# Optimization experiments

Measured on AMD Instinct MI355X. Metric: run time of the kernel, lower is better.

## Reference

```python
import math
import jax, jax.numpy as jnp
from jax import lax
import numpy as np

D_MODEL = 1024
BATCH = 4
SEQ = 8192
DEPTH = 2
DEC_BATCH = 16
DEC_SEQ = 4096

HEAD_DIM = 64
GW = D_MODEL // 4
N_HEADS = GW // HEAD_DIM
MLA_Q_RANK = D_MODEL // 4
MLA_KV_RANK = D_MODEL // 8
MLA_NOPE_DIM = HEAD_DIM
MLA_ROPE_DIM = HEAD_DIM // 2
MLA_V_DIM = HEAD_DIM
ROPE_BASE = 10000.0
ATTN_BLOCK = 128
GRID_W = 64
NA_KH_MAX = 8
NA_KW = 16
NA_QROWS = 2
NA_QCOL = 16
NA_KCOL = 32
HG_CHUNK = 32
RW_W_RANK = 64
RW_A_RANK = 64
RW_G_RANK = 128
RW_DECAY_SCALE = math.exp(-0.5)
RW_GN_EPS = 64e-5
N_EXPERTS = 16
D_EXPERT = 512
CAPACITY = 2
D_PLE = 256
ALPHA = (2 * DEPTH) ** 0.25
BETA = (8 * DEPTH) ** -0.25
A_COLS = MLA_Q_RANK + MLA_KV_RANK + MLA_ROPE_DIM
B_COLS = 3 * GW
C_COLS = 5 * GW
D_COLS = 3 * GW + 2 * RW_W_RANK + 2 * RW_A_RANK + RW_G_RANK
D_IN = A_COLS + B_COLS + C_COLS + D_COLS
F32 = jnp.float32


def _split(z, widths):
    return jnp.split(z, np.cumsum(widths)[:-1].tolist(), axis=-1)


def _rmsnorm(x, g, eps=1e-6):
    xf = x.astype(F32)
    y = xf * lax.rsqrt(jnp.mean(xf * xf, axis=-1, keepdims=True) + eps)
    return (y * g.astype(F32)).astype(x.dtype)


def _layernorm(x, g, b, eps=1e-5):
    xf = x.astype(F32)
    mu = jnp.mean(xf, axis=-1, keepdims=True)
    var = jnp.mean(jnp.square(xf - mu), axis=-1, keepdims=True)
    return ((xf - mu) * lax.rsqrt(var + eps) * g.astype(F32) + b.astype(F32)).astype(x.dtype)


def _rope(x, cos, sin):
    xf = x.astype(F32)
    x1, x2 = jnp.split(xf, 2, axis=-1)
    return jnp.concatenate([x1 * cos - x2 * sin, x1 * sin + x2 * cos], axis=-1).astype(x.dtype)


def _bidir(fwd, bwd):
    return jnp.stack([fwd, jnp.flip(bwd, axis=1)])


def _merge_dirs(o):
    return o[0] + jnp.flip(o[1], axis=1)


def _heads(t):
    return t.reshape(t.shape[:-1] + (N_HEADS, HEAD_DIM))


def _mla(zA, gq, gkv, wuq, wuk, wuv):
    B, N, _ = zA.shape
    cq, ckv, kr = _split(zA, (MLA_Q_RANK, MLA_KV_RANK, MLA_ROPE_DIM))
    q = (_rmsnorm(cq, gq) @ wuq).reshape(B, N, N_HEADS, MLA_NOPE_DIM + MLA_ROPE_DIM)
    q_nope, q_rope = q[..., :MLA_NOPE_DIM], q[..., MLA_NOPE_DIM:]
    ckv = _rmsnorm(ckv, gkv)
    k_nope = (ckv @ wuk).reshape(B, N, N_HEADS, MLA_NOPE_DIM)
    v = (ckv @ wuv).reshape(B, N, N_HEADS, MLA_V_DIM)
    inv_freq = ROPE_BASE ** (-jnp.arange(0, MLA_ROPE_DIM, 2, dtype=F32) / MLA_ROPE_DIM)
    ang = jnp.arange(N, dtype=F32)[:, None] * inv_freq[None, :]
    cos, sin = jnp.cos(ang), jnp.sin(ang)
    q_rope = _rope(q_rope, cos[:, None, :], sin[:, None, :])
    k_rope = _rope(kr, cos, sin)
    scale = (MLA_NOPE_DIM + MLA_ROPE_DIM) ** -0.5
    nb = N // ATTN_BLOCK
    qn = q_nope.reshape(B, nb, ATTN_BLOCK, N_HEADS, MLA_NOPE_DIM).transpose(1, 0, 2, 3, 4)
    qr = q_rope.reshape(B, nb, ATTN_BLOCK, N_HEADS, MLA_ROPE_DIM).transpose(1, 0, 2, 3, 4)

    def block(args):
        qn_b, qr_b = args
        s = (jnp.einsum('bqhd,bkhd->bhqk', qn_b, k_nope)
             + jnp.einsum('bqhr,bkr->bhqk', qr_b, k_rope)).astype(F32) * scale
        pr = jax.nn.softmax(s, axis=-1).astype(v.dtype)
        return jnp.einsum('bhqk,bkhd->bqhd', pr, v)

    o = lax.map(block, (qn, qr))
    return o.transpose(1, 0, 2, 3, 4).reshape(B, N, N_HEADS * MLA_V_DIM)


def _neighbourhood_attention(zB, bias):
    B, N, _ = zB.shape
    rows = N // GRID_W
    kh = min(NA_KH_MAX, rows)
    kbh = min(kh + NA_QROWS - 1, rows)
    n_rb = rows // NA_QROWS
    n_cb = GRID_W // NA_QCOL
    q, k, v = _split(zB, (GW, GW, GW))
    grid = lambda t: t.reshape(B, rows, GRID_W, N_HEADS, HEAD_DIM)
    q = grid(q * (HEAD_DIM ** -0.5)).reshape(B, rows, n_cb, NA_QCOL, N_HEADS, HEAD_DIM)
    qcol = np.arange(n_cb)[:, None] * NA_QCOL + np.arange(NA_QCOL)[None, :]
    kstart = np.clip(np.arange(n_cb) * NA_QCOL - NA_KW // 2, 0, GRID_W - NA_KCOL)
    kcol = kstart[:, None] + np.arange(NA_KCOL)[None, :]
    k = grid(k)[:, :, kcol]
    v = grid(v)[:, :, kcol]
    cstart = np.clip(qcol - NA_KW // 2, 0, GRID_W - NA_KW)
    col_ok = (kcol[:, None, :] >= cstart[..., None]) & (kcol[:, None, :] < cstart[..., None] + NA_KW)
    dcol = np.clip(kcol[:, None, :] - qcol[..., None] + NA_KW - 1, 0, 2 * NA_KW - 2)

    def row_block(rb):
        qrow = rb * NA_QROWS + jnp.arange(NA_QROWS)
        rstart = jnp.clip(qrow - kh // 2, 0, rows - kh)
        k0 = jnp.clip(rstart[0], 0, rows - kbh)
        krow = k0 + jnp.arange(kbh)
        row_ok = (krow[None, :] >= rstart[:, None]) & (krow[None, :] < rstart[:, None] + kh)
        drow = jnp.clip(krow[None, :] - qrow[:, None] + NA_KH_MAX - 1, 0, 2 * NA_KH_MAX - 2)
        q_b = lax.dynamic_slice_in_dim(q, rb * NA_QROWS, NA_QROWS, axis=1)
        k_b = lax.dynamic_slice_in_dim(k, k0, kbh, axis=1)
        v_b = lax.dynamic_slice_in_dim(v, k0, kbh, axis=1)
        s = jnp.einsum('bicuhd,bjcwhd->bhciujw', q_b, k_b).astype(F32)
        s = s + bias[:, drow[None, :, None, :, None], dcol[:, None, :, None, :]].astype(F32)
        mask = row_ok[None, :, None, :, None] & col_ok[:, None, :, None, :]
        s = jnp.where(mask, s, -jnp.inf)
        pr = jax.nn.softmax(s.reshape(s.shape[:-2] + (kbh * NA_KCOL,)), axis=-1)
        pr = pr.reshape(s.shape).astype(v.dtype)
        return jnp.einsum('bhciujw,bjcwhd->bicuhd', pr, v_b)

    o = lax.map(row_block, jnp.arange(n_rb))
    return o.transpose(1, 0, 2, 3, 4, 5, 6).reshape(B, N, GW)


def _hgrn2(zC, lb, gnorm):
    B, N, _ = zC.shape
    L = HG_CHUNK
    nc = N // L
    zf = zC.astype(F32)
    q, f_fw, f_bw, i_in, g = _split(zf, (GW,) * 5)
    lb = lb.astype(F32)
    f_fw = lb[0] + (1.0 - lb[0]) * jax.nn.sigmoid(f_fw)
    f_bw = lb[1] + (1.0 - lb[1]) * jax.nn.sigmoid(f_bw)

    def chunked(t):
        return _heads(t).reshape(2, B, nc, L, N_HEADS, HEAD_DIM).transpose(2, 0, 1, 4, 3, 5)

    qs = chunked(_bidir(q, q))
    ks = chunked(_bidir(1.0 - f_fw, 1.0 - f_bw))
    vs = chunked(_bidir(i_in, i_in))
    gs = chunked(_bidir(jnp.log(f_fw), jnp.log(f_bw)))
    tri = np.tril(np.ones((L, L), dtype=bool))[:, :, None]

    def step(S, inp):
        qc, kc, vc, gc = inp
        b = jnp.cumsum(gc, axis=-2)
        o_inter = jnp.einsum('zbhtd,zbhdv->zbhtv', qc * jnp.exp(b), S)
        diff = b[..., :, None, :] - b[..., None, :, :]
        dec = jnp.exp(jnp.where(tri, diff, -jnp.inf))
        att = jnp.einsum('zbhtd,zbhsd,zbhtsd->zbhts', qc, kc, dec)
        o = o_inter + jnp.einsum('zbhts,zbhsv->zbhtv', att, vc)
        bl = b[..., -1:, :]
        S = (jnp.exp(bl)[..., 0, :, None] * S
             + jnp.einsum('zbhsd,zbhsv->zbhdv', kc * jnp.exp(bl - b), vc))
        return S, o

    S0 = jnp.zeros((2, B, N_HEADS, HEAD_DIM, HEAD_DIM), F32)
    _, o = lax.scan(step, S0, (qs, ks, vs, gs))
    o = o.transpose(1, 2, 0, 4, 3, 5).reshape(2, B, N, N_HEADS, HEAD_DIM)
    o = _rmsnorm(_merge_dirs(o), gnorm.reshape(N_HEADS, HEAD_DIM)).reshape(B, N, GW)
    return (o * jax.nn.silu(g)).astype(zC.dtype)


def _rwkv7(zD, mu, w0, w_up, a0, a_up, g_up, k_k, k_a, r_k, ln_w, ln_b):
    B, N, _ = zD.shape
    zf = zD.astype(F32)
    mu = mu.astype(F32)
    zp = jnp.pad(zf, ((0, 0), (1, 1), (0, 0)))
    zf = zf + mu[0] * (zp[:, :-2] - zf) + mu[1] * (zp[:, 2:] - zf)
    r, k, v, wdf, wdb, adf, adb, gd = _split(
        zf, (GW, GW, GW, RW_W_RANK, RW_W_RANK, RW_A_RANK, RW_A_RANK, RW_G_RANK))
    w0, w_up, a0, a_up = w0.astype(F32), w_up.astype(F32), a0.astype(F32), a_up.astype(F32)
    dec_f = jnp.exp(-RW_DECAY_SCALE * jax.nn.sigmoid(w0[0] + jnp.tanh(wdf) @ w_up[0]))
    dec_b = jnp.exp(-RW_DECAY_SCALE * jax.nn.sigmoid(w0[1] + jnp.tanh(wdb) @ w_up[1]))
    a_f = jax.nn.sigmoid(a0[0] + adf @ a_up[0])
    a_b = jax.nn.sigmoid(a0[1] + adb @ a_up[1])
    g = jax.nn.sigmoid(gd) @ g_up.astype(F32)
    r, k, v = _heads(r), _heads(k), _heads(v)
    dec_f, dec_b, a_f, a_b = _heads(dec_f), _heads(dec_b), _heads(a_f), _heads(a_b)
    kk = k * k_k.astype(F32).reshape(N_HEADS, HEAD_DIM)
    kk = kk / jnp.maximum(jnp.sqrt(jnp.sum(kk * kk, axis=-1, keepdims=True)), 1e-12)
    ka = k_a.astype(F32).reshape(N_HEADS, HEAD_DIM)
    kt_f = k * (1.0 + (a_f - 1.0) * ka)
    kt_b = k * (1.0 + (a_b - 1.0) * ka)
    tm = lambda t: t.transpose(2, 0, 1, 3, 4)
    xs = (tm(_bidir(r, r)), tm(_bidir(dec_f, dec_b)), tm(_bidir(kk, kk)),
          tm(_bidir(a_f, a_b)), tm(_bidir(kt_f, kt_b)), tm(_bidir(v, v)))

    def step(S, inp):
        r_t, w_t, kk_t, a_t, k_t, v_t = inp
        sa = jnp.einsum('zbhvk,zbhk->zbhv', S, -kk_t)
        S = (S * w_t[..., None, :] + sa[..., :, None] * (kk_t * a_t)[..., None, :]
             + v_t[..., :, None] * k_t[..., None, :])
        return S, jnp.einsum('zbhvk,zbhk->zbhv', S, r_t)

    S0 = jnp.zeros((2, B, N_HEADS, HEAD_DIM, HEAD_DIM), F32)
    _, o = lax.scan(step, S0, xs)
    o = _merge_dirs(o.transpose(1, 2, 0, 3, 4))
    o = _layernorm(o, ln_w.reshape(N_HEADS, HEAD_DIM), ln_b.reshape(N_HEADS, HEAD_DIM), RW_GN_EPS)
    bonus = jnp.sum(r * k * r_k.astype(F32).reshape(N_HEADS, HEAD_DIM), axis=-1, keepdims=True) * v
    return ((o + bonus).reshape(B, N, GW) * g).astype(zD.dtype)


def _expert_choice_ffn(x, w_router, w1, w3, w2):
    B, N, D = x.shape
    T = B * N
    xt = x.reshape(T, D)
    aff = jax.nn.softmax((xt @ w_router).astype(F32), axis=-1)
    cap = CAPACITY * T // N_EXPERTS
    gate, idx = lax.top_k(aff.T, cap)

    def body(y, e_in):
# ... rest of the reference not shown
```

## Files before the change

kernel.hip:

```cpp
#include <hip/hip_runtime.h>
#include <hip/hip_cooperative_groups.h>
#include <cstdio>
#include <cmath>
#include <cstring>
namespace cg = cooperative_groups;

typedef unsigned short u16;
using bf16x8 = __attribute__((ext_vector_type(8))) short;
using f32x4 = __attribute__((ext_vector_type(4))) float;
using f32x16 = __attribute__((ext_vector_type(16))) float;

#define REP_INPROJ 0
#define REP_ATTN 0
#define REP_NA 0
#define REP_SCAN 0
#define REP_MOE1 0
#define REP_MOE2 0
#define REP_SYNC 0
#define REP_MIX 0
#define REP_GEMMS 0
#define DI __device__ __forceinline__
#define NTHR 256
#define T_ALL 98304
#define T_SUB 32768
// ... 903 lines not shown
    ka = kb = aa = ab = nka = nkb = naa = nab = make_float4(0.f, 0.f, 0.f, 0.f);             \
    SC_LD(buf_, 0, ra, rb, wa, wb, ta, tb_, ka, kb, aa, ab, vv);                             \
    _Pragma("unroll") for (int s = 0; s < SC_STEPS; s++) {                                   \
      if (s + 1 < SC_STEPS) SC_LD(buf_, s + 1, nra, nrb, nwa, nwb, nta, ntb, nka, nkb, naa, nab, nvv); \
      f32x2 u0 = F2A(ta) * vv, u1 = F2B(ta) * vv, u2 = F2A(tb_) * vv, u3 = F2B(tb_) * vv;     \
      if (RW) {                                                                              \
        f32x2 pa = S0 * F2A(ka), pb = S1 * F2B(ka);                                          \
        pa = S2 * F2A(kb) + pa;                                                              \
        pb = S3 * F2B(kb) + pb;                                                              \
        pa = pa + pb;                                                                        \
        const float sa = -reduce8(pa.x + pa.y);                                              \
        u0 = F2A(aa) * sa + u0;                                                              \
        u1 = F2B(aa) * sa + u1;                                                              \
        u2 = F2A(ab) * sa + u2;                                                              \
        u3 = F2B(ab) * sa + u3;                                                              \
      }                                                                                      \
      S0 = S0 * F2A(wa) + u0;                                                                \
      S1 = S1 * F2B(wa) + u1;                                                                \
      S2 = S2 * F2A(wb) + u2;                                                                \
      S3 = S3 * F2B(wb) + u3;                                                                \
      f32x2 qa = S0 * F2A(ra), qb = S1 * F2B(ra);                                            \
      qa = S2 * F2A(rb) + qa;                                                                \
      qb = S3 * F2B(rb) + qb;                                                                \
      qa = qa + qb;                                                                          \
      const float o = reduce8(qa.x + qa.y);                                                  \
      if (s < 8) oselA = (kq == s) ? o : oselA;                                              \
      else oselB = (kq == s - 8) ? o : oselB;                                                \
      ra = nra; rb = nrb; wa = nwa; wb = nwb; ta = nta; tb_ = ntb;                           \
      ka = nka; kb = nkb; aa = naa; ab = nab; vv = nvv;                                      \
    }                                                                                        \
    pout[kq * ostride] = f2bf(oselA);                                                        \
    pout[(kq + 8) * ostride] = f2bf(oselB);                                                  \
    pout += SC_STEPS * ostride;                                                              \
  }
  uint4 A0 = make_uint4(0, 0, 0, 0), A1 = A0, A2 = A0, B0 = A0, B1 = A0, B2 = A0;
  char* buf0 = lds;
  char* buf1 = lds + BUF;
  const int nch = N / SC_STEPS;
  __syncthreads();
  SC_ISSUE(A0, A1, A2, 0);
  SC_ISSUE(B0, B1, B2, 1);
  SC_STORE(A0, A1, A2, buf0);
  __syncthreads();
  for (int c = 0; c < nch; c += 2) {
    if (c + 2 < nch) SC_ISSUE(A0, A1, A2, c + 2);
    __builtin_amdgcn_sched_barrier(0);
    SC_COMPUTE(buf0);
    __builtin_amdgcn_sched_barrier(0);
    SC_STORE(B0, B1, B2, buf1);
    __syncthreads();
    if (c + 3 < nch) SC_ISSUE(B0, B1, B2, c + 3);
    __builtin_amdgcn_sched_barrier(0);
    SC_COMPUTE(buf1);
    __builtin_amdgcn_sched_barrier(0);
    if (c + 2 < nch) SC_STORE(A0, A1, A2, buf0);
    __syncthreads();
  }
}

template <bool RW>
DI void scan_task16(const Params& p, int task, int N, char* lds, int tid) {
  constexpr int NA = RW ? 5 : 3;
  constexpr int VOFF = SC_STEPS * NA * 256;
  constexpr int BUF = VOFF + SC_STEPS * 64;
  const int lane = tid & 63, wv = tid >> 6, kq = lane & 15, rg = lane >> 4;
  const int rq = task & 3, hh = (task >> 2) & 3, dir = (task >> 4) & 1, b = task >> 5;
  const size_t tb = (size_t)b * N;
  const int sub = tid >> 7, lt = tid & 127, lstep = lt >> 3, lpart = lt & 7;
  const int vstep = lt >> 1, vhalf = lt & 1;
  const u16 *src0 = nullptr, *src1 = nullptr, *src2 = nullptr;
  int dst0 = 0, dst1 = 0, dst2 = 0, st0 = 0, st1 = 0, st2 = 0;
  bool act0 = false, act1 = false, act2 = false, hgw = false;
  int ld;
  const int acol = hh * 64 + lpart * 8;
  const int vcol = hh * 64 + rq * 16 + vhalf * 8;
  const int vdst = VOFF + vstep * 64 + vhalf * 32;
  if (RW) {
    ld = 256;
    act0 = true; st0 = lstep;
    src0 = sub ? (p.dec + (size_t)dir * T_SUB * 256 + acol) : (p.rs + acol);
    dst0 = (lstep * NA + (sub ? 1 : 0)) * 256 + lpart * 32;
    act1 = true; st1 = lstep;
    src1 = sub ? (p.kk + acol) : (p.kt + (size_t)dir * T_SUB * 256 + acol);
    dst1 = (lstep * NA + (sub ? 3 : 2)) * 256 + lpart * 32;
    if (sub == 0) { act2 = true; st2 = lstep; src2 = p.kka + (size_t)dir * T_SUB * 256 + acol; dst2 = (lstep * NA + 4) * 256 + lpart * 32; }
    else { act2 = lt < 32; st2 = vstep; src2 = p.vs + vcol; dst2 = vdst; }
  } else {
    ld = ZLD;
    act0 = true; st0 = lstep;
    src0 = sub ? (p.z + ZC_OFF + 256 * (1 + dir) + acol) : (p.z + ZC_OFF + acol);
    dst0 = (lstep * NA + (sub ? 1 : 0)) * 256 + lpart * 32;
    hgw = sub != 0;
    if (sub == 0) { act1 = lt < 32; st1 = vstep; src1 = p.z + ZC_OFF + 768 + vcol; dst1 = vdst; }
  }
  u16* pout = (RW ? p.oD : p.oC) + (size_t)dir * T_SUB * 256 + hh * 64 + rq * 16 + wv * 4 + rg;
  pout += (tb + (dir ? (N - 1) : 0)) * 256;
  const int ostride = dir ? -256 : 256;

#define SC16_TOK(c_, st_) (tb + (size_t)(dir ? (N - 1 - ((c_) * SC_STEPS + (st_))) : ((c_) * SC_STEPS + (st_))))
#define SC16_ISSUE(Ra, Rb, Rc, c_)                                               \
  {                                                                            \
    if (act0) Ra = *(const uint4*)(src0 + SC16_TOK(c_, st0) * ld);               \
    if (act1) Rb = *(const uint4*)(src1 + SC16_TOK(c_, st1) * ld);               \
    if (act2) Rc = *(const uint4*)(src2 + SC16_TOK(c_, st2) * ld);               \
  }
#define SC16_STORE(Ra, Rb, Rc, buf_)                                             \
  {                                                                            \
    if (act0) sc_store(buf_, dst0, Ra, hgw);                                   \
    if (act1) sc_store(buf_, dst1, Rb, false);                                 \
    if (act2) sc_store(buf_, dst2, Rc, false);                                 \
  }
  f32x2 S01 = {0.f, 0.f}, S23 = {0.f, 0.f};
#define SC16_LD(buf_, s_, r_, w_, t_, k_, a_, v_)                                              \
  {                                                                                          \
    const char* rowp_ = (buf_) + (s_) * NA * 256 + kq * 16;                                  \
    r_ = *(const float4*)(rowp_);                                                            \
    w_ = *(const float4*)(rowp_ + 256);                                                      \
    t_ = *(const float4*)(rowp_ + 512);                                                      \
    if (RW) {                                                                                \
      k_ = *(const float4*)(rowp_ + 768);                                                    \
      a_ = *(const float4*)(rowp_ + 1024);                                                   \
    }                                                                                        \
    v_ = *(const float*)((buf_) + VOFF + (s_) * 64 + (wv * 4 + rg) * 4);                     \
  }
#define SC16_COMPUTE(buf_)                                                                     \
  {                                                                                          \
    float osel = 0.f;                                                                        \
    float4 r4, w4, t4, k4, a4, nr4, nw4, nt4, nk4, na4;                                      \
    float vv, nvv;                                                                           \
    k4 = a4 = nk4 = na4 = make_float4(0.f, 0.f, 0.f, 0.f);                                   \
    SC16_LD(buf_, 0, r4, w4, t4, k4, a4, vv);                                                  \
    _Pragma("unroll") for (int s = 0; s < SC_STEPS; s++) {                                   \
      if (s + 1 < SC_STEPS) SC16_LD(buf_, s + 1, nr4, nw4, nt4, nk4, na4, nvv);                \
      f32x2 ta = f32x2{t4.x, t4.y} * vv, tb2 = f32x2{t4.z, t4.w} * vv;                       \
      if (RW) {                                                                              \
        f32x2 pp = S01 * f32x2{k4.x, k4.y};                                                  \
        pp = S23 * f32x2{k4.z, k4.w} + pp;                                                   \
        const float sa = -reduce16(pp.x + pp.y);                                             \
        ta = f32x2{a4.x, a4.y} * sa + ta;                                                    \
        tb2 = f32x2{a4.z, a4.w} * sa + tb2;                                                  \
      }                                                                                      \
      S01 = S01 * f32x2{w4.x, w4.y} + ta;                                                    \
      S23 = S23 * f32x2{w4.z, w4.w} + tb2;                                                   \
      f32x2 qq = S01 * f32x2{r4.x, r4.y};                                                    \
      qq = S23 * f32x2{r4.z, r4.w} + qq;                                                     \
      const float o = reduce16(qq.x + qq.y);                                                 \
      osel = (kq == s) ? o : osel;                                                           \
      r4 = nr4; w4 = nw4; t4 = nt4; k4 = nk4; a4 = na4; vv = nvv;                            \
    }                                                                                        \
    pout[kq * ostride] = f2bf(osel);                                                         \
    pout += SC_STEPS * ostride;                                                              \
  }
  uint4 A0 = make_uint4(0, 0, 0, 0), A1 = A0, A2 = A0, B0 = A0, B1 = A0, B2 = A0;
  char* buf0 = lds;
  char* buf1 = lds + BUF;
  const int nch = N / SC_STEPS;
  __syncthreads();
  SC16_ISSUE(A0, A1, A2, 0);
  SC16_ISSUE(B0, B1, B2, 1);
  SC16_STORE(A0, A1, A2, buf0);
  __syncthreads();
  for (int c = 0; c < nch; c += 2) {
    if (c + 2 < nch) SC16_ISSUE(A0, A1, A2, c + 2);
    __builtin_amdgcn_sched_barrier(0);
    SC16_COMPUTE(buf0);
    __builtin_amdgcn_sched_barrier(0);
    SC16_STORE(B0, B1, B2, buf1);
    __syncthreads();
    if (c + 3 < nch) SC16_ISSUE(B0, B1, B2, c + 3);
    __builtin_amdgcn_sched_barrier(0);
    SC16_COMPUTE(buf1);
    __builtin_amdgcn_sched_barrier(0);
    if (c + 2 < nch) SC16_STORE(A0, A1, A2, buf0);
    __syncthreads();
  }
}


DI void phase_mix(const Params& p, int l, int B, int N, unsigned* ctr, char* lds, int bid, int nb, int tid) {
  __shared__ int s_task[2];
  const bool wide = (N > 4096);
  const int nper = wide ? B * 32 : B * 16;
  const int nscan = 2 * nper;
  const int nattn = B * 4 * (N >> 7);
  const int nna = B * (N >> 7) * 4;
  const bool prefer_scan = bid < (nb >> 1);
  bool scan_dry = false, attn_dry = false;
  for (;;) {
    if (tid == 0) {
      int kind = -1, task = 0;
      for (int attempt = 0; attempt < 2 && kind < 0; attempt++) {
        const bool try_scan = (attempt == 0) == prefer_scan;
        if (try_scan) {
          if (!scan_dry) {
            const int t = (int)atomicAdd(&ctr[0], 1u);
            if (t < nscan) { kind = 0; task = t; } else scan_dry = true;
          }
        } else {
          if (!attn_dry) {
            const int t = (int)atomicAdd(&ctr[64], 1u);
            if (t < nattn + nna) { kind = 1; task = t; } else attn_dry = true;
          }
        }
      }
      s_task[0] = kind;
      s_task[1] = task;
    }
    __syncthreads();
    const int kind = s_task[0], task = s_task[1];
    __syncthreads();
    if (kind < 0) break;
    if (kind == 0) {
      if (wide) {
        if (task < nper) scan_task16<true>(p, task, N, lds, tid);
        else scan_task16<false>(p, task - nper, N, lds, tid);
      } else {
        if (task < nper) scan_task<true>(p, task, N, lds, tid);
        else scan_task<false>(p, task - nper, N, lds, tid);
      }
    } else {
      if (task < nattn) attn_task(p, task, N, lds, tid);
      else na_task(p, l, task - nattn, N, tid);
    }
  }
}

DI void phase_final(const Params& p, int l, int bid, int nb, int tid) {
  const int lane = tid & 63, wv = tid >> 6, c4 = lane * 4;
  float gn[4], lw[4], lbb[4];
#pragma unroll
  for (int j = 0; j < 4; j++) {
    gn[j] = p.hg_gnorm[l * 256 + c4 + j];
    lw[j] = p.rw_ln_w[l * 256 + c4 + j];
    lbb[j] = p.rw_ln_b[l * 256 + c4 + j];
  }
  for (int t = bid * 4 + wv; t < T_SUB; t += nb * 4) {
    const uint2 ca = *(const uint2*)(p.oC + (size_t)t * 256 + c4);
    const uint2 cb = *(const uint2*)(p.oC + (size_t)(T_SUB + t) * 256 + c4);
    const uint2 cg = *(const uint2*)(p.z + (size_t)t * ZLD + ZC_OFF + 1024 + c4);
    const uint2 da = *(const uint2*)(p.oD + (size_t)t * 256 + c4);
    const uint2 db = *(const uint2*)(p.oD + (size_t)(T_SUB + t) * 256 + c4);
    const float bo = p.bonus[(size_t)t * 4 + (lane >> 4)];
    const uint2 vr = *(const uint2*)(p.vs + (size_t)t * 256 + c4);
    const uint2 gr = *(const uint2*)(p.gD + (size_t)t * 256 + c4);
    {
      float o[4] = {blo(ca.x) + blo(cb.x), bhi(ca.x) + bhi(cb.x), blo(ca.y) + blo(cb.y), bhi(ca.y) + bhi(cb.y)};
      float ss = reduce16(o[0] * o[0] + o[1] * o[1] + o[2] * o[2] + o[3] * o[3]);
      float ri = rsqrtf(ss * (1.f / 64.f) + 1e-6f);
      float g[4] = {blo(cg.x), bhi(cg.x), blo(cg.y), bhi(cg.y)};
      float y[4];
#pragma unroll
      for (int j = 0; j < 4; j++) y[j] = o[j] * ri * gn[j] * (g[j] * sigm(g[j]));
      *(uint2*)(p.cat + (size_t)t * 1024 + 512 + c4) = make_uint2(pack2(y[0], y[1]), pack2(y[2], y[3]));
    }
    {
      float o[4] = {blo(da.x) + blo(db.x), bhi(da.x) + bhi(db.x), blo(da.y) + blo(db.y), bhi(da.y) + bhi(db.y)};
      float mu = reduce16(o[0] + o[1] + o[2] + o[3]) * (1.f / 64.f);
      float d0 = o[0] - mu, d1 = o[1] - mu, d2 = o[2] - mu, d3 = o[3] - mu;
      float var = reduce16(d0 * d0 + d1 * d1 + d2 * d2 + d3 * d3) * (1.f / 64.f);
      float ri = rsqrtf(var + 64e-5f);
      float vv[4] = {blo(vr.x), bhi(vr.x), blo(vr.y), bhi(vr.y)};
      float g[4] = {blo(gr.x), bhi(gr.x), blo(gr.y), bhi(gr.y)};
      float dd[4] = {d0, d1, d2, d3};
      float y[4];
#pragma unroll
      for (int j = 0; j < 4; j++) y[j] = (dd[j] * ri * lw[j] + lbb[j] + bo * vv[j]) * g[j];
      *(uint2*)(p.cat + (size_t)t * 1024 + 768 + c4) = make_uint2(pack2(y[0], y[1]), pack2(y[2], y[3]));
    }
  }
}

DI void phase_wout(const Params& p, int l, int tok0, char* lds, int bid, int nb, int tid) {
  const int NT = 8, MT = T_SUB / 128;
  for (int it = 0;; it++) {
    int nt, mt;
    if (!xcd_tile(it, bid, nb, MT, NT, mt, nt)) break;
    int m0 = mt * 128, n0 = nt * 128;
    auto rowfn = [&](int r) -> const void* { return p.cat + (size_t)(m0 + r) * 1024; };
    auto epi = [&](f32x4(&acc)[4][4], int rbase, int cbase) {
      EPI_LOOP({
        int tg = tok0 + m0 + row;
        float4 xv = *(const float4*)(xin_row(p, l, tg) + n0 + col);
        float4 o = make_float4(ALPHA_F * xv.x + v[0], ALPHA_F * xv.y + v[1], ALPHA_F * xv.z + v[2], ALPHA_F * xv.w + v[3]);
        *(float4*)(p.out + (size_t)tg * 1024 + n0 + col) = o;
      })
    };
    gemm_tile<false>(rowfn, p.wout_t + ((size_t)l * 1024 + n0) * 1024, 1024, epi, lds, tid);
  }
}

template <bool ROUTER>
DI void phase_ln(const Params& p, const float* g, const float* bta, const float* wrouter, int tok0, int ntok, char* lds,
                 int bid, int nb, int tid) {
  const int lane = tid & 63, wv = tid >> 6;
  float* wl = (float*)lds;
  if (ROUTER) {
    __syncthreads();
    for (int i = tid; i < 16384; i += NTHR) {
      int k = i >> 4, e = i & 15;
      wl[e * 1024 + k] = wrouter[i];
    }
    __syncthreads();
  }
  float4 x[4], xn[4];
  {
    const int t0 = bid * 4 + wv;
#pragma unroll
    for (int i = 0; i < 4; i++)
      x[i] = (t0 < ntok) ? *(const float4*)(p.out + (size_t)(tok0 + t0) * 1024 + i * 256 + lane * 4) : make_float4(0.f, 0.f, 0.f, 0.f);
  }
  for (int t = bid * 4 + wv; t < ntok; t += nb * 4) {
    const int tg = tok0 + t;
    float* xr = p.out + (size_t)tg * 1024;
    {
      const int tn = t + nb * 4;
#pragma unroll
      for (int i = 0; i < 4; i++)
        xn[i] = (tn < ntok) ? *(const float4*)(p.out + (size_t)(tok0 + tn) * 1024 + i * 256 + lane * 4) : make_float4(0.f, 0.f, 0.f, 0.f);
    }
    float s = 0.f;
#pragma unroll
    for (int i = 0; i < 4; i++) s += x[i].x + x[i].y + x[i].z + x[i].w;
    float mu = wave_sum(s) * (1.f / 1024.f);
    float vs = 0.f;
#pragma unroll
    for (int i = 0; i < 4; i++) {
      x[i].x -= mu; x[i].y -= mu; x[i].z -= mu; x[i].w -= mu;
      vs += x[i].x * x[i].x + x[i].y * x[i].y + x[i].z * x[i].z + x[i].w * x[i].w;
    }
    float ri = rsqrtf(wave_sum(vs) * (1.f / 1024.f) + 1e-5f);
#pragma unroll
    for (int i = 0; i < 4; i++) {
      float4 gg = *(const float4*)(g + i * 256 + lane * 4);
      float4 bb = *(const float4*)(bta + i * 256 + lane * 4);
      x[i].x = x[i].x * ri * gg.x + bb.x;
      x[i].y = x[i].y * ri * gg.y + bb.y;
      x[i].z = x[i].z * ri * gg.z + bb.z;
      x[i].w = x[i].w * ri * gg.w + bb.w;
      *(float4*)(xr + i * 256 + lane * 4) = x[i];
      *(uint2*)(p.xb + (size_t)tg * 1024 + i * 256 + lane * 4) = make_uint2(pack2(x[i].x, x[i].y), pack2(x[i].z, x[i].w));
    }
    if (ROUTER) {
      float mine = 0.f;
#pragma unroll 1
      for (int e = 0; e < 16; e++) {
        float a = 0.f;
#pragma unroll
        for (int i = 0; i < 4; i++) {
          float4 w = *(const float4*)(wl + e * 1024 + i * 256 + lane * 4);
          a += x[i].x * w.x + x[i].y * w.y + x[i].z * w.z + x[i].w * w.w;
        }
        a = wave_sum(a);
        mine = (lane == e) ? a : mine;
      }
      float mx = mine;
      mx = fmaxf(mx, dpp_f<0xB1>(mx));
      mx = fmaxf(mx, dpp_f<0x4E>(mx));
      mx = fmaxf(mx, dpp_f<0x141>(mx));
      mx = fmaxf(mx, dpp_f<0x140>(mx));
      float ex = __expf(mine - mx);
      float sum = reduce16(ex);
      mine = ex / sum;
      if (lane == 0) p.inv_cnt[tg] = 0;
      if (lane < 16) {
        if (tg < 32768) p.affT[(size_t)lane * 32768 + tg] = mine;
        else p.affT[(size_t)16 * 32768 + (size_t)lane * 65536 + (tg - 32768)] = mine;
      }
    }
#pragma unroll
    for (int i = 0; i < 4; i++) x[i] = xn[i];
  }
}

DI void phase_topk(const Params& p, char* lds, int bid, int nb, int tid) {
  if (bid < 32) {
    unsigned* hist = (unsigned*)lds;
    unsigned* sh = hist + 256;
    unsigned* eqc = sh + 8;
    const int g = bid >> 4, e = bid & 15;
    const int T = g ? 65536 : 32768, cap = T >> 3;
    const int tok0 = g ? 32768 : 0;
    const float* vals = p.affT + (g ? (size_t)16 * 32768 : 0) + (size_t)e * T;
    const float4* v4 = (const float4*)vals;
    const int n4 = T >> 2;
    int* oidx = p.idx + (g ? 65536 : 0) + e * cap;
    float* ogate = p.gate + (g ? 65536 : 0) + e * cap;
    const int slot0 = (g ? 65536 : 0) + e * cap;
    unsigned prefix = 0, mask = 0;
    int remaining = cap;
    for (int pass = 0; pass < 4; pass++) {
      const int shift = 24 - 8 * pass;
      hist[tid] = 0;
      __syncthreads();
      for (int base = 0; base < n4; base += 2048) {
        float4 x[8];
#pragma unroll
        for (int u = 0; u < 8; u++) x[u] = v4[base + u * 256 + tid];
#pragma unroll
        for (int u = 0; u < 8; u++) {
          const unsigned b0 = __float_as_uint(x[u].x), b1 = __float_as_uint(x[u].y), b2 = __float_as_uint(x[u].z), b3 = __float_as_uint(x[u].w);
          if ((b0 & mask) == prefix) atomicAdd(&hist[(b0 >> shift) & 255], 1u);
          if ((b1 & mask) == prefix) atomicAdd(&hist[(b1 >> shift) & 255], 1u);
          if ((b2 & mask) == prefix) atomicAdd(&hist[(b2 >> shift) & 255], 1u);
          if ((b3 & mask) == prefix) atomicAdd(&hist[(b3 >> shift) & 255], 1u);
        }
      }
      __syncthreads();
      if (tid == 0) {
        int cum = 0, sel = 0;
        for (int bq = 255; bq >= 0; bq--) {
          int hc = (int)hist[bq];
          if (cum + hc >= remaining) { sel = bq; break; }
          cum += hc;
        }
        sh[0] = (unsigned)sel;
        sh[1] = (unsigned)(remaining - cum);
        sh[3] = hist[sel];
      }
      __syncthreads();
      prefix |= sh[0] << shift;
      remaining = (int)sh[1];
      mask |= 0xFFu << shift;
      __syncthreads();
    }
    const unsigned thr = prefix;
    const int need = remaining;
    const bool fast = ((int)sh[3] == need);
    if (tid == 0) sh[2] = 0;
    __syncthreads();
    if (fast) {
      for (int base = 0; base < n4; base += 2048) {
        float4 x[8];
#pragma unroll
        for (int u = 0; u < 8; u++) x[u] = v4[base + u * 256 + tid];
#pragma unroll
        for (int u = 0; u < 8; u++) {
          const float xv[4] = {x[u].x, x[u].y, x[u].z, x[u].w};
#pragma unroll
          for (int c = 0; c < 4; c++) {
            if (__float_as_uint(xv[c]) >= thr) {
              const int pos = (int)atomicAdd(&sh[2], 1u);
              const int tok = tok0 + (base + u * 256 + tid) * 4 + c;
              oidx[pos] = tok;
              ogate[pos] = xv[c];
              const int kslot = atomicAdd(&p.inv_cnt[tok], 1);
              p.inv_slot[(size_t)tok * 16 + kslot] = slot0 + pos;
            }
          }
        }
      }
    } else {
      const int ch = T >> 8;
      const float* my = vals + tid * ch;
      int ec = 0;
      for (int i = 0; i < ch; i++) ec += (__float_as_uint(my[i]) == thr) ? 1 : 0;
      eqc[tid] = ec;
      __syncthreads();
      int eq_rank = 0;
      for (int i = 0; i < tid; i++) eq_rank += eqc[i];
      for (int i = 0; i < ch; i++) {
        float v = my[i];
        unsigned u = __float_as_uint(v);
        int pos = -1;
        if (u > thr) {
          pos = (int)atomicAdd(&sh[2], 1u);
        } else if (u == thr) {
          if (eq_rank < need) pos = cap - need + eq_rank;
          eq_rank++;
        }
        if (pos >= 0) {
          const int tok = tok0 + tid * ch + i;
          oidx[pos] = tok;
          ogate[pos] = v;
          const int kslot = atomicAdd(&p.inv_cnt[tok], 1);
          p.inv_slot[(size_t)tok * 16 + kslot] = slot0 + pos;
        }
      }
    }
    __syncthreads();
  }
}

DI void moe_rowinfo(int row0, int l, int& e, int& ioff) {
  if (row0 < 65536) { e = row0 >> 12; }
  else { e = (row0 - 65536) >> 13; }
  ioff = row0;
}

DI void phase_moe1(const Params& p, int l, char* lds, int bid, int nb, int tid) {
  const int NT = 8, MT = 196608 / 128;
  for (int it = 0;; it++) {
    int nt, mt;
    if (!xcd_tile(it, bid, nb, MT, NT, mt, nt)) break;
    int m0 = mt * 128, n0 = nt * 128;
    int e, ioff;
    moe_rowinfo(m0, l, e, ioff);
    const int* ip = p.idx + ioff;
    auto rowfn = [&](int r) -> const void* { return p.xb + (size_t)ip[r] * 1024; };
    u16* H = p.H;
    auto epi = [&](f32x4(&acc)[4][4], int rbase, int cbase) {
#pragma unroll
      for (int m = 0; m < 4; m++)
#pragma unroll
        for (int n = 0; n < 4; n += 2) {
          int row = rbase + m * 16;
          int col = cbase + n * 16;
          int blk = (n0 + (col & ~31)) >> 1;
          int hc = blk + (col & 15);
          f32x4 a = acc[m][n], bq = acc[m][n + 1];
          f32x4 o;
          for (int j = 0; j < 4; j++) o[j] = a[j] * sigm(a[j]) * bq[j];
          st_bf4(H + (size_t)(m0 + row) * 512 + hc, o);
        }
    };
    gemm_tile<false>(rowfn, p.w13_t + ((size_t)(l * 16 + e) * 1024 + n0) * 1024, 1024, epi, lds, tid);
  }
}

DI void phase_moe2(const Params& p, int l, char* lds, int bid, int nb, int tid) {
  TileIter it{bid, nb, 0};
  {
    const int NT = 8, MT = 196608 / 128;
    for (int itx = 0;; itx++) {
      int nt, mt;
      if (!xcd_tile(itx, bid, nb, MT, NT, mt, nt)) break;
      int m0 = mt * 128, n0 = nt * 128;
      int e, ioff;
      moe_rowinfo(m0, l, e, ioff);
      auto rowfn = [&](int r) -> const void* { return p.H + (size_t)(m0 + r) * 512; };
      u16* O = p.O;
      auto epi = [&](f32x4(&acc)[4][4], int rbase, int cbase) {
        EPI_LOOP({ st_bf4(O + (size_t)(m0 + row) * 1024 + n0 + col, v); })
      };
      gemm_tile<false>(rowfn, p.w2_t + ((size_t)(l * 16 + e) * 1024 + n0) * 512, 512, epi, lds, tid);
    }
  }
  {
    const int NT = 8, MT = T_ALL / 128;
    for (int itx = 0;; itx++) {
      int nt, mt;
      if (!xcd_tile(itx, bid, nb, MT, NT, mt, nt)) break;
      int m0 = mt * 128, n0 = nt * 128;
      auto rowfn = [&](int r) -> const void* {
        int tg = m0 + r;
        return tg < 32768 ? p.p_prompt + ((size_t)l * 32768 + tg) * 256 : p.p_sample + ((size_t)l * 65536 + (tg - 32768)) * 256;
      };
      auto epi = [&](f32x4(&acc)[4][4], int rbase, int cbase) {
        EPI_LOOP({ st_bf4(p.xb + (size_t)(m0 + row) * 1024 + n0 + col, v); })
      };
      gemm_tile<true>(rowfn, p.wp_t + ((size_t)l * 1024 + n0) * 256, 256, epi, lds, tid);
    }
  }
}

DI void phase_combine(const Params& p, int bid, int nb, int tid) {
  const int lane = tid & 63, wv = tid >> 6;
  u16* ub = p.H;
  const int stride = nb * 4;
  int t = bid * 4 + wv;
  float4 a[4], an[4];
  int cnt = 0, myslot = 0, cntn = 0, myslotn = 0;
  if (t < T_ALL) {
#pragma unroll
    for (int i = 0; i < 4; i++) a[i] = *(const float4*)(p.out + (size_t)t * 1024 + i * 256 + lane * 4);
    cnt = p.inv_cnt[t];
    myslot = p.inv_slot[(size_t)t * 16 + (lane & 15)];
  }
  for (; t < T_ALL; t += stride) {
    float* xr = p.out + (size_t)t * 1024;
    const int tn = t + stride;
    if (tn < T_ALL) {
#pragma unroll
      for (int i = 0; i < 4; i++) an[i] = *(const float4*)(p.out + (size_t)tn * 1024 + i * 256 + lane * 4);
      cntn = p.inv_cnt[tn];
      myslotn = p.inv_slot[(size_t)tn * 16 + (lane & 15)];
    }
    const float mygate = ((lane & 15) < cnt) ? p.gate[myslot] : 0.f;
#pragma unroll
    for (int i = 0; i < 4; i++) a[i] = make_float4(a[i].x * ALPHA_F, a[i].y * ALPHA_F, a[i].z * ALPHA_F, a[i].w * ALPHA_F);
    for (int j0 = 0; j0 < cnt; j0 += 4) {
      uint2 r[4][4];
      float g[4];
#pragma unroll
      for (int jj = 0; jj < 4; jj++) {
        const int j = (j0 + jj < cnt) ? (j0 + jj) : j0;
        const int slot = __shfl(myslot, j);
        g[jj] = (j0 + jj < cnt) ? __shfl(mygate, j) : 0.f;
        const u16* orow = p.O + (size_t)slot * 1024 + lane * 4;
#pragma unroll
        for (int i = 0; i < 4; i++) r[jj][i] = *(const uint2*)(orow + i * 256);
      }
#pragma unroll
      for (int jj = 0; jj < 4; jj++)
#pragma unroll
        for (int i = 0; i < 4; i++) {
          a[i].x += g[jj] * blo(r[jj][i].x);
          a[i].y += g[jj] * bhi(r[jj][i].x);
          a[i].z += g[jj] * blo(r[jj][i].y);
          a[i].w += g[jj] * bhi(r[jj][i].y);
        }
    }
#pragma unroll
    for (int i = 0; i < 4; i++) {
      *(float4*)(xr + i * 256 + lane * 4) = a[i];
      *(uint2*)(ub + (size_t)t * 1024 + i * 256 + lane * 4) = make_uint2(pack2(a[i].x, a[i].y), pack2(a[i].z, a[i].w));
    }
#pragma unroll
    for (int i = 0; i < 4; i++) a[i] = an[i];
    cnt = cntn;
    myslot = myslotn;
  }
}

DI void phase_ple(const Params& p, int l, char* lds, int bid, int nb, int tid) {
  const int NT = 8, MT = T_ALL / 128;
  for (int it = 0;; it++) {
    int nt, mt;
    if (!xcd_tile(it, bid, nb, MT, NT, mt, nt)) break;
    int m0 = mt * 128, n0 = nt * 128;
    auto rowfn = [&](int r) -> const void* { return p.H + (size_t)(m0 + r) * 1024; };
    auto epi = [&](f32x4(&acc)[4][4], int rbase, int cbase) {
      EPI_LOOP({
        size_t o = (size_t)(m0 + row) * 1024 + n0 + col;
        float4 u = *(const float4*)(p.out + o);
        uint2 pr = *(const uint2*)(p.xb + o);
        *(float4*)(p.out + o) = make_float4(u.x + sigm(v[0]) * blo(pr.x), u.y + sigm(v[1]) * bhi(pr.x),
                                            u.z + sigm(v[2]) * blo(pr.y), u.w + sigm(v[3]) * bhi(pr.y));
      })
    };
    gemm_tile<false>(rowfn, p.wg_t + ((size_t)l * 1024 + n0) * 1024, 1024, epi, lds, tid);
  }
}

#define XB_TMO      128
#define XB_XCNT(j)  (256  + 64 * (j))
#define XB_XSUB(j)  (1280 + 64 * (j))
#define XB_XGEN(j)  (2304 + 64 * (j))
#define XB_TOP      3328
#define XB_TOPGEN   3392
#define XCD_BAR_WORDS 3456
#define XB_SPIN_CAP (1u << 22)
#define LAS __attribute__((address_space(3)))
DI unsigned xb_ld(unsigned* p) { return __hip_atomic_load(p, __ATOMIC_RELAXED, __HIP_MEMORY_SCOPE_AGENT); }
DI unsigned xb_add(unsigned* p, unsigned v) { return __hip_atomic_fetch_add(p, v, __ATOMIC_RELAXED, __HIP_MEMORY_SCOPE_AGENT); }
DI unsigned xb_xcc_id() { return (unsigned)__builtin_amdgcn_s_getreg((3 << 11) | 20) & 0xFu; }
#define XB_SPIN(cond, bar) do { unsigned _sp = 0; while (cond) { __builtin_amdgcn_s_sleep(1); \
    if ((++_sp & 255u) == 0u) { if (xb_ld(&(bar)[XB_TMO])) break; if (_sp > XB_SPIN_CAP) { atomicAdd(&(bar)[XB_TMO], 1u); break; } } } } while (0)
struct XcdBarrier { unsigned* bar; unsigned x; volatile LAS unsigned* st; };
DI XcdBarrier xcd_barrier_post(unsigned* bar, volatile LAS unsigned* st) {
  XcdBarrier b; b.bar = bar; b.x = xb_xcc_id(); b.st = st;
  if (threadIdx.x == 0) (void)xb_add(&bar[XB_XCNT(b.x)], 1u);
  return b;
}
DI void xcd_barrier_complete(unsigned* bar, unsigned x, unsigned& nloc, unsigned& nx) {
  const unsigned G = gridDim.x * gridDim.y * gridDim.z;
  unsigned sum, cnt, mine, sp = 0u;
  for (;;) {
    sum = 0u; cnt = 0u; mine = 0u;
#pragma unroll
    for (unsigned j = 0; j < 16; ++j) { const unsigned c = xb_ld(&bar[XB_XCNT(j)]); sum += c; cnt += (c > 0u) ? 1u : 0u; mine = (j == x) ? c : mine; }
    if (sum == G) break;
    __builtin_amdgcn_s_sleep(1);
    if ((++sp & 255u) == 0u) { if (xb_ld(&bar[XB_TMO])) break; if (sp > XB_SPIN_CAP) { atomicAdd(&bar[XB_TMO], 1u); break; } }
  }
  nloc = mine > 0u ? mine : 1u; nx = cnt > 0u ? cnt : 1u;
}
DI void xcd_barrier(const XcdBarrier& b) {
  asm volatile("s_waitcnt vmcnt(0)" ::: "memory");
  __syncthreads();
  if (threadIdx.x == 0) {
    unsigned* bar = b.bar;
    __builtin_amdgcn_s_waitcnt(0);
    unsigned nloc = b.st[0], nx = b.st[1];
    if (nloc == 0u) { xcd_barrier_complete(bar, b.x, nloc, nx); b.st[0] = nloc; b.st[1] = nx; }
    const unsigned old = xb_add(&bar[XB_XSUB(b.x)], 1u);
    const unsigned gen = old / nloc;
    if (old + 1u == (gen + 1u) * nloc) {
      __builtin_amdgcn_fence(__ATOMIC_RELEASE, "agent");
      asm volatile("s_waitcnt vmcnt(0)" ::: "memory");
      const unsigned og = xb_add(&bar[XB_TOP], 1u);
      const unsigned tg = og / nx;
      if (og + 1u == (tg + 1u) * nx) xb_add(&bar[XB_TOPGEN], 1u);
      else XB_SPIN(xb_ld(&bar[XB_TOPGEN]) == tg, bar);
      __builtin_amdgcn_fence(__ATOMIC_ACQUIRE, "agent");
      xb_add(&bar[XB_XGEN(b.x)], 1u);
      asm volatile("s_waitcnt vmcnt(0)" ::: "memory");
    } else {
      XB_SPIN(xb_ld(&bar[XB_XGEN(b.x)]) == gen, bar);
      __builtin_amdgcn_fence(__ATOMIC_ACQUIRE, "agent");
      asm volatile("s_waitcnt vmcnt(0)" ::: "memory");
    }
  }
  __syncthreads();
}

__global__ void __launch_bounds__(NTHR, 2) mega(Params p) {
  __shared__ __attribute__((aligned(16))) char lds[73728];
  cg::grid_group grid = cg::this_grid();
  const int tid0 = threadIdx.x, bid0 = blockIdx.x, nb = gridDim.x;
  __shared__ uint4 xb_words;
  if (tid0 == 0) xb_words = make_uint4(0u, 0u, 0u, 0u);
  __syncthreads();
  const XcdBarrier xb = xcd_barrier_post(p.bar, (volatile LAS unsigned*)&xb_words);
  int pc = 0;
#define PHASE(...)                                      \
  {                                                     \
    if (pc >= p.pb && pc < p.pe) {                      \
      if (pc == p.pb + 1) grid.sync();                  \
      else if (pc > p.pb + 1) xcd_barrier(xb);          \
      int tid = tid0, bid = bid0;                       \
      asm volatile("" : "+v"(tid), "+s"(bid));          \
      __VA_ARGS__;                                      \
    }                                                   \
    pc++;                                               \
  }
  PHASE(phase_convert(p, lds, bid, nb, tid));
  for (int i = 0; i < REP_SYNC; i++) PHASE((void)0);
  for (int l = 0; l < 2; l++) {
    for (int sg = 0; sg < 3; sg++) {
      const int tok0 = sg * T_SUB;
      const int B = sg == 0 ? 4 : 8, N = sg == 0 ? 8192 : 4096;
      PHASE(phase_inproj(p, l, tok0, lds, bid, nb, tid));
#if REP_INPROJ || REP_GEMMS
      PHASE(phase_inproj(p, l, tok0, lds, bid, nb, tid));
#endif
      PHASE(phase_prep(p, l, N, bid, nb, tid));
      PHASE(phase_smallgemm(p, l, B, N, lds, bid, nb, tid));
#if REP_GEMMS
      PHASE(phase_smallgemm(p, l, B, N, lds, bid, nb, tid));
#endif
      PHASE(phase_mix(p, l, B, N, p.bar + XCD_BAR_WORDS + (l * 3 + sg) * 128, lds, bid, nb, tid));
#if REP_MIX
      PHASE(phase_mix(p, l, B, N, p.bar + XCD_BAR_WORDS + (6 + l * 3 + sg) * 128, lds, bid, nb, tid));
#endif
      PHASE(phase_final(p, l, bid, nb, tid));
      PHASE(phase_wout(p, l, tok0, lds, bid, nb, tid));
      PHASE(phase_ln<true>(p, p.ln1_g + l * 1024, p.ln1_b + l * 1024, p.moe_router + (size_t)l * 16384, tok0, T_SUB, lds, bid, nb, tid));
    }
    PHASE(phase_topk(p, lds, bid, nb, tid));
    PHASE(phase_moe1(p, l, lds, bid, nb, tid));
#if REP_MOE1 || REP_GEMMS
    PHASE(phase_moe1(p, l, lds, bid, nb, tid));
#endif
    PHASE(phase_moe2(p, l, lds, bid, nb, tid));
#if REP_GEMMS
    PHASE(phase_moe2(p, l, lds, bid, nb, tid));
#endif
    PHASE(phase_combine(p, bid, nb, tid));
    PHASE(phase_ple(p, l, lds, bid, nb, tid));
    PHASE(phase_ln<false>(p, p.ln2_g + l * 1024, p.ln2_b + l * 1024, nullptr, 0, T_ALL, lds, bid, nb, tid));
  }
}

#define N_PHASES 1000
#ifndef FUSED
#define FUSED 1
#endif

extern "C" void kernel_launch(void* const* d_in, const int* in_sizes, int n_in, void* d_out, int out_size, void* d_ws,
                              size_t ws_size, hipStream_t stream) {
  static int grid_blocks = 0;
  if (!grid_blocks) {
    int dev = 0, cus = 0, per_cu = 0;
    (void)hipGetDevice(&dev);
    (void)hipDeviceGetAttribute(&cus, hipDeviceAttributeMultiprocessorCount, dev);
    (void)hipOccupancyMaxActiveBlocksPerMultiprocessor(&per_cu, mega, NTHR, 0);
    if (per_cu > 2) per_cu = 2;
    if (per_cu < 1) per_cu = 1;
    grid_blocks = cus * per_cu;
  }
  Params p;
  memset(&p, 0, sizeof(p));
  const float* const* in = (const float* const*)d_in;
  int k = 0;
  p.x_prompt = in[k++]; p.x_sample = in[k++]; p.p_prompt = in[k++]; p.p_sample = in[k++];
  p.w_in = in[k++]; p.mla_gq = in[k++]; p.mla_gkv = in[k++]; p.mla_wuq = in[k++]; p.mla_wuk = in[k++]; p.mla_wuv = in[k++];
  p.na_bias = in[k++]; p.hg_lb = in[k++]; p.hg_gnorm = in[k++];
  p.rw_mu = in[k++]; p.rw_w0 = in[k++]; p.rw_w_up = in[k++]; p.rw_a0 = in[k++]; p.rw_a_up = in[k++]; p.rw_g_up = in[k++];
  p.rw_kk = in[k++]; p.rw_ka = in[k++]; p.rw_rk = in[k++]; p.rw_ln_w = in[k++]; p.rw_ln_b = in[k++];
  p.w_out = in[k++]; p.ln1_g = in[k++]; p.ln1_b = in[k++]; p.moe_router = in[k++]; p.moe_w1 = in[k++]; p.moe_w3 = in[k++];
  p.moe_w2 = in[k++]; p.ln2_g = in[k++]; p.ln2_b = in[k++]; p.ple_gate = in[k++]; p.ple_proj = in[k++];
  p.out = (float*)d_out;
  char* ws = (char*)d_ws;
  size_t off = 0;
  auto take = [&](size_t bytes) { char* r = ws + off; off += (bytes + 255) & ~(size_t)255; return r; };
  p.w_in_t = (u16*)take((size_t)2 * 3712 * 1024 * 2);
  p.wuq_t = (u16*)take((size_t)2 * 384 * 256 * 2);
  p.wkv_t = (u16*)take((size_t)2 * 512 * 128 * 2);
  p.wup_t = (u16*)take((size_t)4 * 256 * 64 * 2);
  p.aup_t = (u16*)take((size_t)4 * 256 * 64 * 2);
  p.gup_t = (u16*)take((size_t)2 * 256 * 128 * 2);
  p.wout_t = (u16*)take((size_t)2 * 1024 * 1024 * 2);
  p.w13_t = (u16*)take((size_t)32 * 1024 * 1024 * 2);
  p.w2_t = (u16*)take((size_t)32 * 1024 * 512 * 2);
  p.wg_t = (u16*)take((size_t)2 * 1024 * 1024 * 2);
  p.wp_t = (u16*)take((size_t)2 * 1024 * 256 * 2);
  p.ropec = (float*)take((size_t)8192 * 16 * 4);
  p.ropes = (float*)take((size_t)8192 * 16 * 4);
  p.lb = (float*)take(1024 * 4);
  p.affT = (float*)take((size_t)16 * T_ALL * 4);
  p.gate = (float*)take((size_t)196608 * 4);
  p.idx = (int*)take((size_t)196608 * 4);
  p.bar = (unsigned*)take((size_t)(XCD_BAR_WORDS + 12 * 128) * 4);
  p.inv_cnt = (int*)take((size_t)T_ALL * 4);
  p.inv_slot = (int*)take((size_t)T_ALL * 16 * 4);
  p.xb = (u16*)take((size_t)T_ALL * 1024 * 2);
  const size_t stage0 = off;
  p.z = (u16*)take((size_t)T_SUB * ZLD * 2);
  p.cat = (u16*)take((size_t)T_SUB * 1024 * 2);
  p.Q = (u16*)take((size_t)T_SUB * 384 * 2);
  p.Kb = (u16*)take((size_t)T_SUB * 384 * 2);
  p.Vt = (u16*)take((size_t)T_SUB * 256 * 2);
  p.cqn = (u16*)take((size_t)T_SUB * 256 * 2);
  p.ckvn = (u16*)take((size_t)T_SUB * 128 * 2);
  p.S1 = (u16*)take((size_t)T_SUB * 384 * 2);
  p.rs = (u16*)take((size_t)T_SUB * 256 * 2);
  p.ks = (u16*)take((size_t)T_SUB * 256 * 2);
  p.vs = (u16*)take((size_t)T_SUB * 256 * 2);
  p.kk = (u16*)take((size_t)T_SUB * 256 * 2);
  p.gD = (u16*)take((size_t)T_SUB * 256 * 2);
  p.dec = (u16*)take((size_t)2 * T_SUB * 256 * 2);
  p.kka = (u16*)take((size_t)2 * T_SUB * 256 * 2);
  p.kt = (u16*)take((size_t)2 * T_SUB * 256 * 2);
  p.oC = (u16*)take((size_t)2 * T_SUB * 256 * 2);
  p.oD = (u16*)take((size_t)2 * T_SUB * 256 * 2);
  p.bonus = (float*)take((size_t)T_SUB * 4 * 4);
  off = stage0;
  p.O = (u16*)take((size_t)196608 * 1024 * 2);
  p.H = (u16*)take((size_t)196608 * 512 * 2);
  for (int i = 0; i < 16; i++) p.inv_freq[i] = pow(10000.0, -(double)i / 16.0);
  (void)hipMemsetAsync(p.bar, 0, (size_t)(XCD_BAR_WORDS + 12 * 128) * 4, stream);
#if FUSED
  p.pb = 0;
  p.pe = N_PHASES;
  {
    void* args[] = {&p};
    hipError_t e = hipLaunchCooperativeKernel((void*)mega, dim3(grid_blocks), dim3(NTHR), args, 0, stream);
    if (e != hipSuccess) fprintf(stderr, "cooperative launch failed: %s (grid %d)\n", hipGetErrorString(e), grid_blocks);
  }
#else
  for (int ph = 0; ph < N_PHASES; ph++) {
    p.pb = ph;
    p.pe = ph + 1;
    void* args[] = {&p};
    hipError_t e = hipLaunchCooperativeKernel((void*)mega, dim3(grid_blocks), dim3(NTHR), args, 0, stream);
    if (e != hipSuccess) fprintf(stderr, "cooperative launch failed: %s (grid %d)\n", hipGetErrorString(e), grid_blocks);
  }
#endif
}
```

Baseline: 14.93 ms.

## Keep inter-phase residual stream in bf16 instead of fp32 through MoE/PLE/LN

The residual after LN1 is no longer written back as fp32. The combine phase reads the bf16 copy, and the PLE epilogue reads bf16 u from H and the bf16 projection (now stored in the out buffer). It writes bf16 into O, which the second LN then reads. This removes several fp32 read/write passes over a 98K x 1024 tensor, cutting memory traffic. The cost is extra rounding of the residual stream and reuse of buffers across phases, which raises precision and aliasing risk.

```diff
diff --git a/kernel.hip b/kernel.hip
--- a/kernel.hip
+++ b/kernel.hip
@@ -1229,21 +1229,29 @@
     }
     __syncthreads();
   }
+  auto ln_load = [&](float4 (&d)[4], int trow, bool ok) {
+#pragma unroll
+    for (int i = 0; i < 4; i++) {
+      if (!ok) { d[i] = make_float4(0.f, 0.f, 0.f, 0.f); continue; }
+      if (ROUTER) {
+        d[i] = *(const float4*)(p.out + (size_t)trow * 1024 + i * 256 + lane * 4);
+      } else {
+        const uint2 r = *(const uint2*)(p.O + (size_t)trow * 1024 + i * 256 + lane * 4);
+        d[i] = make_float4(blo(r.x), bhi(r.x), blo(r.y), bhi(r.y));
+      }
+    }
+  };
   float4 x[4], xn[4];
   {
     const int t0 = bid * 4 + wv;
-#pragma unroll
-    for (int i = 0; i < 4; i++)
-      x[i] = (t0 < ntok) ? *(const float4*)(p.out + (size_t)(tok0 + t0) * 1024 + i * 256 + lane * 4) : make_float4(0.f, 0.f, 0.f, 0.f);
+    ln_load(x, tok0 + t0, t0 < ntok);
   }
   for (int t = bid * 4 + wv; t < ntok; t += nb * 4) {
     const int tg = tok0 + t;
     float* xr = p.out + (size_t)tg * 1024;
     {
       const int tn = t + nb * 4;
-#pragma unroll
-      for (int i = 0; i < 4; i++)
-        xn[i] = (tn < ntok) ? *(const float4*)(p.out + (size_t)(tok0 + tn) * 1024 + i * 256 + lane * 4) : make_float4(0.f, 0.f, 0.f, 0.f);
+      ln_load(xn, tok0 + tn, tn < ntok);
     }
     float s = 0.f;
 #pragma unroll
@@ -1264,7 +1272,7 @@
       x[i].y = x[i].y * ri * gg.y + bb.y;
       x[i].z = x[i].z * ri * gg.z + bb.z;
       x[i].w = x[i].w * ri * gg.w + bb.w;
-      *(float4*)(xr + i * 256 + lane * 4) = x[i];
+      if (!ROUTER) *(float4*)(xr + i * 256 + lane * 4) = x[i];
       *(uint2*)(p.xb + (size_t)tg * 1024 + i * 256 + lane * 4) = make_uint2(pack2(x[i].x, x[i].y), pack2(x[i].z, x[i].w));
     }
     if (ROUTER) {
@@ -1473,7 +1481,7 @@
         return tg < 32768 ? p.p_prompt + ((size_t)l * 32768 + tg) * 256 : p.p_sample + ((size_t)l * 65536 + (tg - 32768)) * 256;
       };
       auto epi = [&](f32x4(&acc)[4][4], int rbase, int cbase) {
-        EPI_LOOP({ st_bf4(p.xb + (size_t)(m0 + row) * 1024 + n0 + col, v); })
+        EPI_LOOP({ st_bf4((u16*)p.out + (size_t)(m0 + row) * 1024 + n0 + col, v); })
       };
       gemm_tile<true>(rowfn, p.wp_t + ((size_t)l * 1024 + n0) * 256, 256, epi, lds, tid);
     }
@@ -1485,26 +1493,29 @@
   u16* ub = p.H;
   const int stride = nb * 4;
   int t = bid * 4 + wv;
-  float4 a[4], an[4];
+  uint2 xr_[4], xn_[4];
   int cnt = 0, myslot = 0, cntn = 0, myslotn = 0;
+#pragma unroll
+  for (int i = 0; i < 4; i++) xr_[i] = xn_[i] = make_uint2(0, 0);
   if (t < T_ALL) {
 #pragma unroll
-    for (int i = 0; i < 4; i++) a[i] = *(const float4*)(p.out + (size_t)t * 1024 + i * 256 + lane * 4);
+    for (int i = 0; i < 4; i++) xr_[i] = *(const uint2*)(p.xb + (size_t)t * 1024 + i * 256 + lane * 4);
     cnt = p.inv_cnt[t];
     myslot = p.inv_slot[(size_t)t * 16 + (lane & 15)];
   }
   for (; t < T_ALL; t += stride) {
-    float* xr = p.out + (size_t)t * 1024;
     const int tn = t + stride;
     if (tn < T_ALL) {
 #pragma unroll
-      for (int i = 0; i < 4; i++) an[i] = *(const float4*)(p.out + (size_t)tn * 1024 + i * 256 + lane * 4);
+      for (int i = 0; i < 4; i++) xn_[i] = *(const uint2*)(p.xb + (size_t)tn * 1024 + i * 256 + lane * 4);
       cntn = p.inv_cnt[tn];
       myslotn = p.inv_slot[(size_t)tn * 16 + (lane & 15)];
     }
     const float mygate = ((lane & 15) < cnt) ? p.gate[myslot] : 0.f;
-#pragma unroll
-    for (int i = 0; i < 4; i++) a[i] = make_float4(a[i].x * ALPHA_F, a[i].y * ALPHA_F, a[i].z * ALPHA_F, a[i].w * ALPHA_F);
+    float4 a[4];
+#pragma unroll
+    for (int i = 0; i < 4; i++)
+      a[i] = make_float4(blo(xr_[i].x) * ALPHA_F, bhi(xr_[i].x) * ALPHA_F, blo(xr_[i].y) * ALPHA_F, bhi(xr_[i].y) * ALPHA_F);
     for (int j0 = 0; j0 < cnt; j0 += 4) {
       uint2 r[4][4];
       float g[4];
@@ -1528,12 +1539,10 @@
         }
     }
 #pragma unroll
-    for (int i = 0; i < 4; i++) {
-      *(float4*)(xr + i * 256 + lane * 4) = a[i];
+    for (int i = 0; i < 4; i++)
       *(uint2*)(ub + (size_t)t * 1024 + i * 256 + lane * 4) = make_uint2(pack2(a[i].x, a[i].y), pack2(a[i].z, a[i].w));
-    }
-#pragma unroll
-    for (int i = 0; i < 4; i++) a[i] = an[i];
+#pragma unroll
+    for (int i = 0; i < 4; i++) xr_[i] = xn_[i];
     cnt = cntn;
     myslot = myslotn;
   }
@@ -1549,10 +1558,14 @@
     auto epi = [&](f32x4(&acc)[4][4], int rbase, int cbase) {
       EPI_LOOP({
         size_t o = (size_t)(m0 + row) * 1024 + n0 + col;
-        float4 u = *(const float4*)(p.out + o);
-        uint2 pr = *(const uint2*)(p.xb + o);
-        *(float4*)(p.out + o) = make_float4(u.x + sigm(v[0]) * blo(pr.x), u.y + sigm(v[1]) * bhi(pr.x),
-                                            u.z + sigm(v[2]) * blo(pr.y), u.w + sigm(v[3]) * bhi(pr.y));
+        const uint2 ur = *(const uint2*)(p.H + o);
+        const uint2 pr = *(const uint2*)((const u16*)p.out + o);
+        f32x4 w4;
+        w4[0] = blo(ur.x) + sigm(v[0]) * blo(pr.x);
+        w4[1] = bhi(ur.x) + sigm(v[1]) * bhi(pr.x);
+        w4[2] = blo(ur.y) + sigm(v[2]) * blo(pr.y);
+        w4[3] = bhi(ur.y) + sigm(v[3]) * bhi(pr.y);
+        st_bf4(p.O + o, w4);
       })
     };
     gemm_tile<false>(rowfn, p.wg_t + ((size_t)l * 1024 + n0) * 1024, 1024, epi, lds, tid);
```

Measured after the change: 14.69 ms. About the same (-1.6%).
